# Optimization experiments

Measured on AMD Instinct MI355X. Metric: run time of the kernel, lower is better.

Reference implementation:

```python
import math
import jax, jax.numpy as jnp
from jax import lax

D_MODEL = 1024
BATCH = 32
SEQ = 256
DEPTH = 2
DEC_BATCH = 8
DEC_SEQ = 1024
PAST_LEN = 512

GRID_W = 64
HEAD_DIM = 64
Q_BLOCK = 128
EPS = 1e-6
ROPE_BASE = 10000.0

LRU_WIDTH = 256
LRU_BLOCKS = 4
LRU_BW = LRU_WIDTH // LRU_BLOCKS
LRU_C = 8.0
CONV_W = 4
CONV_LEFT = 2

GQA_Q_HEADS = 4
GQA_KV_HEADS = 2
GQA_WIDTH = GQA_Q_HEADS * HEAD_DIM
GQA_KV_WIDTH = GQA_KV_HEADS * HEAD_DIM

DIFF_HEADS = 4
DIFF_WIDTH = DIFF_HEADS * 2 * HEAD_DIM

D_MIX = LRU_WIDTH + GQA_WIDTH + DIFF_WIDTH
IN_SIZES = (LRU_WIDTH, LRU_WIDTH, GQA_WIDTH, GQA_KV_WIDTH, GQA_KV_WIDTH, GQA_WIDTH,
            DIFF_WIDTH, DIFF_WIDTH, DIFF_WIDTH, DIFF_WIDTH)
N_IN = sum(IN_SIZES)
IN_OFFSETS = tuple(sum(IN_SIZES[:i + 1]) for i in range(len(IN_SIZES) - 1))


def lambda_init(layer):
    return 0.8 - 0.6 * math.exp(-0.3 * layer)


def rms_norm(x, g):
    xf = x.astype(jnp.float32)
    y = xf * lax.rsqrt(jnp.mean(xf * xf, axis=-1, keepdims=True) + EPS)
    return (y * g.astype(jnp.float32)).astype(x.dtype)


def centred_dwconv(x, w, b):
    T = x.shape[1]
    xp = jnp.pad(x, ((0, 0), (CONV_LEFT, CONV_W - 1 - CONV_LEFT), (0, 0)))
    out = xp[:, 0:T] * w[0] + b
    for j in range(1, CONV_W):
        out = out + xp[:, j:j + T] * w[j]
    return out


def _rotate(x, ang):
    half = x.shape[-1] // 2
    x1, x2 = x[..., :half], x[..., half:]
    cos = jnp.cos(ang)[None, :, None, :]
    sin = jnp.sin(ang)[None, :, None, :]
    return jnp.concatenate([x1 * cos - x2 * sin, x2 * cos + x1 * sin], axis=-1)


def axial_rope(x, n_rows):
    d = x.shape[-1]
    quarter = d // 4
    inv = jnp.power(ROPE_BASE, -jnp.arange(quarter, dtype=jnp.float32) / quarter)
    row = jnp.repeat(jnp.arange(n_rows, dtype=jnp.float32), GRID_W)
    col = jnp.tile(jnp.arange(GRID_W, dtype=jnp.float32), n_rows)
    xf = x.astype(jnp.float32)
    half = d // 2
    out = jnp.concatenate([_rotate(xf[..., :half], row[:, None] * inv[None]),
                           _rotate(xf[..., half:], col[:, None] * inv[None])], axis=-1)
    return out.astype(x.dtype)


def gqa_attend(q, k, v):
    B, Tq, Hq, d = q.shape
    Hkv = k.shape[2]
    G = Hq // Hkv
    nb = Tq // Q_BLOCK
    scale = HEAD_DIM ** -0.5
    qb = q.reshape(B, nb, Q_BLOCK, Hkv, G, d).swapaxes(0, 1)

    def one(qblk):
        s = jnp.einsum('bqhgd,bkhd->bhgqk', qblk, k).astype(jnp.float32) * scale
        p = jax.nn.softmax(s, axis=-1).astype(v.dtype)
        return jnp.einsum('bhgqk,bkhd->bqhgd', p, v)

    o = lax.map(one, qb)
    return o.swapaxes(0, 1).reshape(B, Tq, Hq * v.shape[-1])


def diff_attend(q, k, v, lam):
    B, Tq, H, _, d = q.shape
    nb = Tq // Q_BLOCK
    scale = HEAD_DIM ** -0.5
    qb = q.reshape(B, nb, Q_BLOCK, H, 2, d).swapaxes(0, 1)

    def one(qblk):
        s = jnp.einsum('bqhcd,bkhcd->bhcqk', qblk, k).astype(jnp.float32) * scale
        p = jax.nn.softmax(s, axis=-1)
        w = p[:, :, 0] - lam * p[:, :, 1]
        return jnp.einsum('bhqk,bkhe->bqhe', w.astype(v.dtype), v)

    o = lax.map(one, qb)
    return o.swapaxes(0, 1).reshape(B, Tq, H, v.shape[-1])


def rglru_scan(u, wa, ba, wx, bx, lam, h0, reverse):
    B, T, W = u.shape
    ub = u.reshape(B, T, LRU_BLOCKS, LRU_BW)
    r = jax.nn.sigmoid(jnp.einsum('btnc,ncd->btnd', ub, wa).reshape(B, T, W) + ba)
    i = jax.nn.sigmoid(jnp.einsum('btnc,ncd->btnd', ub, wx).reshape(B, T, W) + bx)
    log_a = -LRU_C * r.astype(jnp.float32) * jax.nn.softplus(-lam.astype(jnp.float32))
    a = jnp.exp(log_a)
    inp = jnp.sqrt(-jnp.expm1(2.0 * log_a)) * (i * u).astype(jnp.float32)

    def step(h, xs):
        a_t, x_t = xs
        h = a_t * h + x_t
        return h, h

    hT, ys = lax.scan(step, h0.astype(jnp.float32),
                      (a.swapaxes(0, 1), inp.swapaxes(0, 1)), reverse=reverse)
    return ys.swapaxes(0, 1).astype(u.dtype), hT.astype(u.dtype)


def mixer(h, p, layer, ctx):
    B, T, _ = h.shape
    z = h @ p['w_in']
    (lru_x, lru_g, gq, gk, gv, gg, dq, dk, dv, dg) = jnp.split(z, IN_OFFSETS, axis=-1)

    u = centred_dwconv(lru_x, p['conv_w'], p['conv_b'])
    if ctx is None:
        h0 = jnp.zeros((B, 2, LRU_WIDTH), dtype=u.dtype)
    else:
        h0 = ctx[4]
    yf, hf = rglru_scan(u, p['wa'][0], p['ba'][0], p['wx'][0], p['bx'][0], p['lam'][0],
                        h0[:, 0], reverse=False)
    yb, hb = rglru_scan(u, p['wa'][1], p['ba'][1], p['wx'][1], p['bx'][1], p['lam'][1],
                        h0[:, 1], reverse=True)
    lru_out = (yf + yb) * jax.nn.silu(lru_g)
    lru_state = jnp.stack([hf, hb], axis=1)

    q = rms_norm(gq.reshape(B, T, GQA_Q_HEADS, HEAD_DIM), p['gqa_gq'])
    k = rms_norm(gk.reshape(B, T, GQA_KV_HEADS, HEAD_DIM), p['gqa_gk'])
    v = gv.reshape(B, T, GQA_KV_HEADS, HEAD_DIM)

    dqr = dq.reshape(B, T, DIFF_HEADS, 2, HEAD_DIM)
    dkr = dk.reshape(B, T, DIFF_HEADS, 2, HEAD_DIM)
    dvr = dv.reshape(B, T, DIFF_HEADS, 2 * HEAD_DIM)

    if ctx is None:
        k_all, v_all, dk_all, dv_all = k, v, dkr, dvr
    else:
        n_rows = T // GRID_W
        q = axial_rope(q, n_rows)
        k_all = jnp.concatenate([ctx[0], axial_rope(k, n_rows)], axis=1)
        v_all = jnp.concatenate([ctx[1], v], axis=1)
        dqr = axial_rope(dqr.reshape(B, T, 2 * DIFF_HEADS, HEAD_DIM), n_rows).reshape(dqr.shape)
        dk_rot = axial_rope(dkr.reshape(B, T, 2 * DIFF_HEADS, HEAD_DIM), n_rows).reshape(dkr.shape)
        dk_all = jnp.concatenate([ctx[2], dk_rot], axis=1)
        dv_all = jnp.concatenate([ctx[3], dvr], axis=1)

    gqa_out = gqa_attend(q, k_all, v_all) * jax.nn.silu(gg)

    dl = p['diff_lam'].astype(jnp.float32)
    lam_i = lambda_init(layer)
    lam = jnp.exp(jnp.sum(dl[0] * dl[1])) - jnp.exp(jnp.sum(dl[2] * dl[3])) + lam_i
    do = diff_attend(dqr, dk_all, dv_all, lam)
    do = rms_norm(do, p['diff_gsub']) * (1.0 - lam_i)
    diff_out = do.reshape(B, T, DIFF_WIDTH) * jax.nn.silu(dg)

    out = jnp.concatenate([lru_out, gqa_out, diff_out], axis=-1) @ p['w_out']
    return out, (k, v, dkr, dvr, lru_state)


def adaln_prenorm(x, cond, w_mod, b_mod, g_pre):
    mod = jax.nn.silu(cond) @ w_mod + b_mod
    shift, scale, gate = jnp.split(mod[:, None, :], 3, axis=-1)
    return rms_norm(x, g_pre) * (1.0 + scale) + shift, gate


def setup_inputs(seed: int = 0) -> dict:
    key = jax.random.key(seed)
    ks = jax.random.split(key, 32)
    f32 = jnp.float32
    nrm = lambda k, s: jax.random.normal(k, s, dtype=f32)
    a_init = jax.random.uniform(ks[20], (DEPTH, 2, LRU_WIDTH), dtype=f32, minval=0.9, maxval=0.999)
    s_init = a_init ** (1.0 / LRU_C)
    return {
        "x_prompt": nrm(ks[0], (BATCH, SEQ, D_MODEL)),
        "x_sample": nrm(ks[1], (DEC_BATCH, DEC_SEQ, D_MODEL)),
        "cache_gqa_k": nrm(ks[2], (DEC_BATCH, DEPTH, PAST_LEN, GQA_KV_HEADS, HEAD_DIM)),
        "cache_gqa_v": nrm(ks[3], (DEC_BATCH, DEPTH, PAST_LEN, GQA_KV_HEADS, HEAD_DIM)),
        "cache_diff_k": nrm(ks[4], (DEC_BATCH, DEPTH, PAST_LEN, DIFF_HEADS, 2, HEAD_DIM)),
        "cache_diff_v": nrm(ks[5], (DEC_BATCH, DEPTH, PAST_LEN, DIFF_HEADS, 2 * HEAD_DIM)),
        "state_lru": 0.5 * nrm(ks[6], (DEC_BATCH, DEPTH, 2, LRU_WIDTH)),
        "c": nrm(ks[7], (DEC_BATCH, D_MODEL)),
        "c_ctx": nrm(ks[8], (D_MODEL,)),
        "w_mod": 0.5 * D_MODEL ** -0.5 * nrm(ks[9], (DEPTH, D_MODEL, 3 * D_MODEL)),
        "b_mod": 0.02 * nrm(ks[10], (DEPTH, 3 * D_MODEL)),
        "g_pre": 1.0 + 0.02 * nrm(ks[11], (DEPTH, D_MODEL)),
        "g_post": 1.0 + 0.02 * nrm(ks[12], (DEPTH, D_MODEL)),
        "w_in": D_MODEL ** -0.5 * nrm(ks[13], (DEPTH, D_MODEL, N_IN)),
        "w_out": D_MIX ** -0.5 * nrm(ks[14], (DEPTH, D_MIX, D_MODEL)),
        "lru_conv_w": CONV_W ** -0.5 * nrm(ks[15], (DEPTH, CONV_W, LRU_WIDTH)),
        "lru_conv_b": 0.02 * nrm(ks[16], (DEPTH, LRU_WIDTH)),
        "lru_wa": LRU_BW ** -0.5 * nrm(ks[17], (DEPTH, 2, LRU_BLOCKS, LRU_BW, LRU_BW)),
        "lru_ba": 0.02 * nrm(ks[18], (DEPTH, 2, LRU_WIDTH)),
        "lru_wx": LRU_BW ** -0.5 * nrm(ks[19], (DEPTH, 2, LRU_BLOCKS, LRU_BW, LRU_BW)),
        "lru_bx": 0.02 * nrm(ks[21], (DEPTH, 2, LRU_WIDTH)),
        "lru_lambda": jnp.log(s_init) - jnp.log1p(-s_init),
        "gqa_gq": 1.0 + 0.02 * nrm(ks[22], (DEPTH, HEAD_DIM)),
        "gqa_gk": 1.0 + 0.02 * nrm(ks[23], (DEPTH, HEAD_DIM)),
        "diff_lam": 0.1 * nrm(ks[24], (DEPTH, 4, HEAD_DIM)),
        "diff_gsub": 1.0 + 0.02 * nrm(ks[25], (DEPTH, 2 * HEAD_DIM)),
    }


def reference(x_prompt, x_sample, cache_gqa_k, cache_gqa_v, cache_diff_k, cache_diff_v, state_lru,
              c, c_ctx, w_mod, b_mod, g_pre, g_post, w_in, w_out, lru_conv_w, lru_conv_b,
              lru_wa, lru_ba, lru_wx, lru_bx, lru_lambda, gqa_gq, gqa_gk, diff_lam, diff_gsub):
    def layer_params(l):
        return {'w_in': w_in[l], 'w_out': w_out[l], 'conv_w': lru_conv_w[l], 'conv_b': lru_conv_b[l],
                'wa': lru_wa[l], 'ba': lru_ba[l], 'wx': lru_wx[l], 'bx': lru_bx[l],
                'lam': lru_lambda[l], 'gqa_gq': gqa_gq[l], 'gqa_gk': gqa_gk[l],
                'diff_lam': diff_lam[l], 'diff_gsub': diff_gsub[l]}

    x = x_prompt
    gks, gvs, dks, dvs, sts = [], [], [], [], []
    for l in range(DEPTH):
        p = layer_params(l)
        h, gate = adaln_prenorm(x, c_ctx[None, :], w_mod[l], b_mod[l], g_pre[l])
        y, (gk, gv, dk, dv, st) = mixer(h, p, l, None)
        x = x + gate * rms_norm(y, g_post[l])
        gks.append(gk); gvs.append(gv); dks.append(dk); dvs.append(dv); sts.append(st)
    y_prompt = x

    x = x_sample
    for l in range(DEPTH):
        p = layer_params(l)
        h, gate = adaln_prenorm(x, c, w_mod[l], b_mod[l], g_pre[l])
        ctx = (cache_gqa_k[:, l], cache_gqa_v[:, l], cache_diff_k[:, l], cache_diff_v[:, l],
               state_lru[:, l])
        y, _ = mixer(h, p, l, ctx)
        x = x + gate * rms_norm(y, g_post[l])
    y_sample = x

    new_gqa_k = jnp.stack(gks, axis=1)
    new_gqa_v = jnp.stack(gvs, axis=1)
    new_diff_k = jnp.stack(dks, axis=1)
    new_diff_v = jnp.stack(dvs, axis=1)
    new_lru = jnp.stack(sts, axis=1)
    return (y_prompt, y_sample, new_gqa_k, new_gqa_v, new_diff_k, new_diff_v, new_lru)
```

## Files before the change

### kernel.hip

```cpp
#include <hip/hip_runtime.h>
#include <cstdio>
#include <cstdint>

#define DI __device__ __forceinline__
#define LAS __attribute__((address_space(3)))
typedef unsigned short bf16;
typedef short bf16x8 __attribute__((ext_vector_type(8)));
typedef short s16x4 __attribute__((ext_vector_type(4)));
typedef float f32x2 __attribute__((ext_vector_type(2)));
typedef float f32x4 __attribute__((ext_vector_type(4)));
typedef float f32x16 __attribute__((ext_vector_type(16)));
typedef unsigned u32x2 __attribute__((ext_vector_type(2)));
typedef unsigned u32x4 __attribute__((ext_vector_type(4)));

constexpr int DM = 1024, NIN = 3328, NTOK = 16384, NCTX = 8192;
constexpr int CTX_T = 256, LAT_T = 1024, LAT_TK = 1536;
constexpr float EPS = 1e-6f;
constexpr float QSCALE = 0.18033688011112042f;
constexpr int NTHREADS = 512;

constexpr size_t MiB = 1u << 20;
constexpr size_t WS_CTL = 0, CTL_BYTES = 64 * 1024;
constexpr size_t WS_MOD = 1 * MiB;
constexpr size_t WS_ROPE = 1 * MiB + 256 * 1024;
// ... 485 lines not shown
#pragma unroll
            for (int o = 1; o < 64; o <<= 1) ss += __shfl_xor(ss, o);
            const float rs = 1.0f / sqrtf(ss * (1.0f / 1024.0f) + EPS);
            const float* gate = mod + (size_t)(post_l * 9 + cidx) * 3072 + 2048; const float* gp = p.in[I_GPOST] + post_l * 1024;
#pragma unroll
            for (int j = 0; j < 4; ++j) { const f32x4 g4 = *(const f32x4*)(gate + 256 * j + 4 * c.lane), p4 = *(const f32x4*)(gp + 256 * j + 4 * c.lane);
                v[j] = v[j] + g4 * (y[j] * rs * p4);
                *(f32x4*)(p.out + (size_t)m * 1024 + 256 * j + 4 * c.lane) = v[j]; }
        }
        if (pre_l >= 0) {
            float ss = 0.f;
#pragma unroll
            for (int j = 0; j < 4; ++j) ss += (v[j][0] * v[j][0] + v[j][1] * v[j][1]) + (v[j][2] * v[j][2] + v[j][3] * v[j][3]);
#pragma unroll
            for (int o = 1; o < 64; o <<= 1) ss += __shfl_xor(ss, o);
            const float rs = 1.0f / sqrtf(ss * (1.0f / 1024.0f) + EPS);
            const float* sh = mod + (size_t)(pre_l * 9 + cidx) * 3072; const float* scl = sh + 1024; const float* gpre = p.in[I_GPRE] + pre_l * 1024;
#pragma unroll
            for (int j = 0; j < 4; ++j) { const f32x4 s4 = *(const f32x4*)(sh + 256 * j + 4 * c.lane), c4 = *(const f32x4*)(scl + 256 * j + 4 * c.lane), g4 = *(const f32x4*)(gpre + 256 * j + 4 * c.lane);
                const f32x4 h = (v[j] * rs * g4) * (c4 + 1.0f) + s4;
                u32x2 w; w.x = pk2(h[0], h[1]); w.y = pk2(h[2], h[3]);
                *(u32x2*)(H + (size_t)m * 1024 + 256 * j + 4 * c.lane) = w; }
        }
    }
}

DI void transpose_item(const float* W, int N, bf16* WT, int K, int k0, int n0, int R0, float* scr, int lane) {
#pragma unroll 8
    for (int i = 0; i < 32; ++i) { const int kk = 2 * i + (lane >> 5); scr[kk * 33 + (lane & 31)] = W[(size_t)(k0 + kk) * N + n0 + (lane & 31)]; }
    LDS_WAIT();
    const int cc = lane & 7;
#pragma unroll
    for (int j = 0; j < 4; ++j) { const int n = (lane >> 3) + 8 * j; const float* s = scr + (8 * cc) * 33 + n;
        u32x4 o; o.x = pk2(s[0 * 33], s[1 * 33]); o.y = pk2(s[2 * 33], s[3 * 33]); o.z = pk2(s[4 * 33], s[5 * 33]); o.w = pk2(s[6 * 33], s[7 * 33]);
        *(u32x4*)(WT + (size_t)(R0 + n) * K + k0 + 8 * cc) = o; }
    LDS_WAIT();
}
DI void convert_weights(const Params& p, const Ctx& c) {
    float* scr = (float*)(c.lds + c.wave * 16384);
    const int gw = c.bid * 8 + c.wave, NGW = c.G * 8;
    constexpr int I_IN = 16 * 104, I_OUT = 16 * 32, NITEMS = 2 * (I_IN + I_OUT);
    for (int it = gw; it < NITEMS; it += NGW) {
        int r = it; const int l = r / (I_IN + I_OUT); r -= l * (I_IN + I_OUT);
        if (r < I_IN) { const int kb = r / 104, nb = r % 104, n0 = 32 * nb, pn = n0 >> 8, within = n0 & 255, wc = within >> 6, bj = (within >> 5) & 1;
            transpose_item(p.in[I_WIN] + (size_t)l * 1024 * NIN, NIN, (bf16*)(p.ws + WS_WIN) + (size_t)l * NIN * 1024, 1024, 64 * kb, n0, 256 * pn + 128 * bj + 32 * wc, scr, c.lane);
        } else { r -= I_IN; const int kb = r / 32, nb = r % 32;
            transpose_item(p.in[I_WOUT] + (size_t)l * 1024 * 1024, 1024, (bf16*)(p.ws + WS_WOUT) + (size_t)l * 1024 * 1024, 1024, 64 * kb, 32 * nb, 32 * nb, scr, c.lane); }
    }
    bf16* wg = (bf16*)(p.ws + WS_WG);
    for (int i = c.bid * NTHREADS + c.tid; i < 2 * 2 * 2 * 4 * 4096; i += c.G * NTHREADS) {
        const int cc = i & 63, d = (i >> 6) & 63, n = (i >> 12) & 3, gate = (i >> 14) & 1, dir = (i >> 15) & 1, l = i >> 16;
        const float v = (gate ? p.in[I_WX] : p.in[I_WA])[(size_t)(((l * 2 + dir) * 4 + n) * 64 + cc) * 64 + d];
        wg[i] = (bf16)(pk2(v, 0.f) & 0xffffu);
    }
}
DI void convert_caches(const Params& p, const Ctx& c, int l) {
    const int gt = c.bid * NTHREADS + c.tid, NGT = c.G * NTHREADS;
    {
        const float* src = p.in[I_CGK]; bf16* dst = (bf16*)(p.ws + WS_KGL);
        for (int i = gt; i < 8 * 2 * 512 * 16; i += NGT) { const int d4 = i & 15, key = (i >> 4) & 511, kvh = (i >> 13) & 1, b = i >> 14;
            const f32x4 v = *(const f32x4*)(src + ((size_t)(b * 2 + l) * 512 + key) * 128 + kvh * 64 + 4 * d4);
            u32x2 w; w.x = pk2(v[0], v[1]); w.y = pk2(v[2], v[3]); *(u32x2*)(dst + ((size_t)(b * 2 + kvh) * 1536 + key) * 64 + 4 * d4) = w; }
    }
    {
        const float* src = p.in[I_CDK]; bf16* dst = (bf16*)(p.ws + WS_KDL);
        for (int i = gt; i < 8 * 8 * 512 * 16; i += NGT) { const int d4 = i & 15, key = (i >> 4) & 511, idx = (i >> 13) & 7, b = i >> 16;
            const f32x4 v = *(const f32x4*)(src + ((size_t)(b * 2 + l) * 512 + key) * 512 + idx * 64 + 4 * d4);
            u32x2 w; w.x = pk2(v[0], v[1]); w.y = pk2(v[2], v[3]); *(u32x2*)(dst + ((size_t)(b * 8 + idx) * 1536 + key) * 64 + 4 * d4) = w; }
    }
    {
        const float* src = p.in[I_CGV]; bf16* dst = (bf16*)(p.ws + WS_VGL);
        for (int i = gt; i < 8 * 2 * 128 * 64; i += NGT) { const int dv = i & 63, k4 = (i >> 6) & 127, kvh = (i >> 13) & 1, b = i >> 14;
            const float* s = src + ((size_t)(b * 2 + l) * 512 + 4 * k4) * 128 + kvh * 64 + dv;
            u32x2 w; w.x = pk2(s[0], s[128]); w.y = pk2(s[256], s[384]); *(u32x2*)(dst + ((size_t)(b * 2 + kvh) * 64 + dv) * 1536 + 4 * k4) = w; }
    }
    {
        const float* src = p.in[I_CDV]; bf16* dst = (bf16*)(p.ws + WS_VDL);
        for (int i = gt; i < 8 * 4 * 128 * 128; i += NGT) { const int dv = i & 127, k4 = (i >> 7) & 127, h = (i >> 14) & 3, b = i >> 16;
            const float* s = src + ((size_t)(b * 2 + l) * 512 + 4 * k4) * 512 + h * 128 + dv;
            u32x2 w; w.x = pk2(s[0], s[512]); w.y = pk2(s[1024], s[1536]); *(u32x2*)(dst + ((size_t)(b * 4 + h) * 128 + dv) * 1536 + 4 * k4) = w; }
    }
}

DI void phase_lru_gates(const Params& p, const Ctx& c, int l) {
    float* U = (float*)(c.lds + c.wave * 8704);
    const int n = c.wave & 3, dir = c.wave >> 2, r = c.lane & 31, h = c.lane >> 5;
    const bf16* wg = (const bf16*)(p.ws + WS_WG) + (size_t)(((l * 2 + dir) * 2) * 4 + n) * 4096;
    bf16x8 Bf[2][2][4];
#pragma unroll
    for (int g2 = 0; g2 < 2; ++g2)
#pragma unroll
        for (int dt = 0; dt < 2; ++dt)
#pragma unroll
            for (int ks = 0; ks < 4; ++ks) Bf[g2][dt][ks] = *(const bf16x8*)(wg + (size_t)g2 * 4 * 4096 + (32 * dt + r) * 64 + 16 * ks + 8 * h);
    float ba[2], bx[2], cd[2];
#pragma unroll
    for (int dt = 0; dt < 2; ++dt) { const int ch = (l * 2 + dir) * 256 + 64 * n + 32 * dt + r;
        ba[dt] = p.in[I_BA][ch]; bx[dt] = p.in[I_BX][ch]; cd[dt] = -8.0f * log1pf(expf(-p.in[I_LAM][ch])); }
    const int chl = 64 * n + c.lane;
    const float w0 = p.in[I_CONVW][(l * 4 + 0) * 256 + chl], w1 = p.in[I_CONVW][(l * 4 + 1) * 256 + chl], w2 = p.in[I_CONVW][(l * 4 + 2) * 256 + chl], w3 = p.in[I_CONVW][(l * 4 + 3) * 256 + chl];
    const float cb = p.in[I_CONVB][l * 256 + chl];
    const float* LX = (const float*)(p.ws + WS_LX);
    float* Ab = (float*)(p.ws + WS_R1) + (size_t)dir * NTOK * 256;
    float* Xb = (float*)(p.ws + WS_R1) + (size_t)(2 + dir) * NTOK * 256;
    for (int tile = c.bid; tile < 512; tile += c.G) {
        const int tok0 = tile * 32;
        int seq0, T;
        if (tok0 < NCTX) { seq0 = tok0 & ~255; T = 256; } else { seq0 = NCTX + ((tok0 - NCTX) & ~1023); T = 1024; }
        const int t0 = tok0 - seq0;
        float xw[35];
#pragma unroll
        for (int i = 0; i < 35; ++i) { const int t = t0 - 2 + i; xw[i] = (t >= 0 && t < T) ? LX[(size_t)(seq0 + t) * 256 + chl] : 0.f; }
#pragma unroll
        for (int tt = 0; tt < 32; ++tt) U[tt * 68 + c.lane] = cb + w0 * xw[tt] + w1 * xw[tt + 1] + w2 * xw[tt + 2] + w3 * xw[tt + 3];
        LDS_WAIT();
        bf16x8 Af[4];
#pragma unroll
        for (int ks = 0; ks < 4; ++ks) { const f32x4 a0 = *(const f32x4*)(U + r * 68 + 16 * ks + 8 * h), a1 = *(const f32x4*)(U + r * 68 + 16 * ks + 8 * h + 4);
            u32x4 w; w.x = pk2(a0[0], a0[1]); w.y = pk2(a0[2], a0[3]); w.z = pk2(a1[0], a1[1]); w.w = pk2(a1[2], a1[3]); Af[ks] = __builtin_bit_cast(bf16x8, w); }
        f32x16 acc[2][2];
#pragma unroll
        for (int g2 = 0; g2 < 2; ++g2)
#pragma unroll
            for (int dt = 0; dt < 2; ++dt) {
#pragma unroll
                for (int i = 0; i < 16; ++i) acc[g2][dt][i] = 0.f;
#pragma unroll
                for (int ks = 0; ks < 4; ++ks) acc[g2][dt] = MFMA32(Af[ks], Bf[g2][dt][ks], acc[g2][dt]);
            }
#pragma unroll
        for (int dt = 0; dt < 2; ++dt)
#pragma unroll
            for (int i = 0; i < 16; ++i) {
                const int tt = (i & 3) + 8 * (i >> 2) + 4 * h, d = 32 * dt + r;
                const float uu = U[tt * 68 + d];
                const float rr = sigm_f(acc[0][dt][i] + ba[dt]), ii = sigm_f(acc[1][dt][i] + bx[dt]);
                const float la = rr * cd[dt];
                const float a = __expf(la), om = -expm1f(2.0f * la);
                const size_t o = (size_t)(tok0 + tt) * 256 + 64 * n + d;
                Ab[o] = a; Xb[o] = sqrtf(om) * ii * uu;
            }
        LDS_WAIT();
    }
}

DI void scan_unit(const Params& p, const Ctx& c, int l, int sidx) {
    const bool lat = sidx < 8; const int b = lat ? sidx : sidx - 8, T = lat ? 1024 : 256, tok0 = lat ? NCTX + b * 1024 : b * 256;
    const int n = c.wave & 3, dir = c.wave >> 2, ch = 64 * n + c.lane;
    const float* __restrict__ A = (const float*)(p.ws + WS_R1) + (size_t)dir * NTOK * 256 + (size_t)tok0 * 256 + ch;
    const float* __restrict__ X = (const float*)(p.ws + WS_R1) + (size_t)(2 + dir) * NTOK * 256 + (size_t)tok0 * 256 + ch;
    float* __restrict__ Yo = (float*)(p.ws + (dir ? WS_YB : WS_YF)) + (size_t)tok0 * 256 + ch;
    float hst = lat ? p.in[I_SLRU][((b * 2 + l) * 2 + dir) * 256 + ch] : 0.f;
    float a0[8], x0[8], a1[8], x1[8];
    const int nb = T / 8;
#define SCAN_T(k) (dir ? (T - 1 - (k)) : (k))
#pragma unroll
    for (int i = 0; i < 8; ++i) { const int t = SCAN_T(i); a0[i] = A[(size_t)t * 256]; x0[i] = X[(size_t)t * 256]; }
    for (int blk = 0; blk < nb; blk += 2) {
#pragma unroll
        for (int i = 0; i < 8; ++i) { const int t = SCAN_T((blk + 1) * 8 + i); a1[i] = A[(size_t)t * 256]; x1[i] = X[(size_t)t * 256]; }
#pragma unroll
        for (int i = 0; i < 8; ++i) { const int t = SCAN_T(blk * 8 + i); hst = a0[i] * hst + x0[i]; Yo[(size_t)t * 256] = hst; }
        if (blk + 2 < nb) {
#pragma unroll
            for (int i = 0; i < 8; ++i) { const int t = SCAN_T((blk + 2) * 8 + i); a0[i] = A[(size_t)t * 256]; x0[i] = X[(size_t)t * 256]; }
        }
#pragma unroll
        for (int i = 0; i < 8; ++i) { const int t = SCAN_T((blk + 1) * 8 + i); hst = a1[i] * hst + x1[i]; Yo[(size_t)t * 256] = hst; }
    }
#undef SCAN_T
    if (!lat) p.out[OUT_LRU + (size_t)((b * 2 + l) * 2 + dir) * 256 + ch] = hst;
    VM_WAIT();
    __builtin_amdgcn_fence(__ATOMIC_RELEASE, "workgroup");
    __syncthreads();
    __builtin_amdgcn_fence(__ATOMIC_ACQUIRE, "agent");
    const float* YF = (const float*)(p.ws + WS_YF); const float* YB = (const float*)(p.ws + WS_YB);
    const bf16* GS = (const bf16*)(p.ws + WS_GS); bf16* MIX = (bf16*)(p.ws + WS_HM);
    for (int i = c.tid; i < T * 64; i += NTHREADS) { const int tok = tok0 + (i >> 6), c4 = (i & 63) * 4;
        const f32x4 yf = *(const f32x4*)(YF + (size_t)tok * 256 + c4), yb = *(const f32x4*)(YB + (size_t)tok * 256 + c4);
        const u32x2 g = *(const u32x2*)(GS + (size_t)tok * 1024 + c4);
        u32x2 w; w.x = pk2((yf[0] + yb[0]) * bflo(g.x), (yf[1] + yb[1]) * bfhi(g.x)); w.y = pk2((yf[2] + yb[2]) * bflo(g.y), (yf[3] + yb[3]) * bfhi(g.y));
        *(u32x2*)(MIX + (size_t)tok * 1024 + c4) = w; }
}

constexpr int AT_KB = 9216, AT_VOFF = 18432, AT_BUF = 36864;
template <int DV>
DI void attn_unit(const Params& p, const Ctx& c, int l, bool lat, int b, int hd, int qb) {
    constexpr int NK = DV == 128 ? 2 : 1, NV = DV / 64, NDT = DV / 32;
    const int Tk = lat ? LAT_TK : CTX_T;
    const int tokb = lat ? NCTX + b * LAT_T + qb * 128 : b * CTX_T + qb * 128;
    const int side = c.wave >> 2, wq = c.wave & 3, r = c.lane & 31, h = c.lane >> 5;
    const int tok = tokb + 32 * wq + r;
    const bf16* Qp = DV == 64 ? (const bf16*)(p.ws + WS_QG) + (size_t)tok * 256 + 64 * (2 * hd + side) : (const bf16*)(p.ws + WS_QD) + (size_t)tok * 512 + 64 * (2 * hd + side);
    const bf16* Kb[NK];
    const bf16* Vb;
    if (DV == 64) { Kb[0] = lat ? (const bf16*)(p.ws + WS_KGL) + (size_t)(b * 2 + hd) * 1536 * 64 : (const bf16*)(p.ws + WS_KGC) + (size_t)(b * 2 + hd) * 256 * 64;
        Vb = lat ? (const bf16*)(p.ws + WS_VGL) + (size_t)(b * 2 + hd) * 64 * 1536 : (const bf16*)(p.ws + WS_VGC) + (size_t)(b * 2 + hd) * 64 * 256; }
    else {
#pragma unroll
        for (int s = 0; s < NK; ++s) Kb[s] = lat ? (const bf16*)(p.ws + WS_KDL) + (size_t)(b * 8 + 2 * hd + s) * 1536 * 64 : (const bf16*)(p.ws + WS_KDC) + (size_t)(b * 8 + 2 * hd + s) * 256 * 64;
        Vb = lat ? (const bf16*)(p.ws + WS_VDL) + (size_t)(b * 4 + hd) * 128 * 1536 : (const bf16*)(p.ws + WS_VDC) + (size_t)(b * 4 + hd) * 128 * 256; }
    bf16x8 qf[4];
#pragma unroll
    for (int ks = 0; ks < 4; ++ks) qf[ks] = *(const bf16x8*)(Qp + 16 * ks + 8 * h);
    const int srow = c.tid >> 3, sch = c.tid & 7;
    u32x4 kreg[NK], vreg[NV];
    unsigned char* lds = c.lds;
#define STAGE_LOAD(k0_) do { const int k0__ = (k0_); \
        _Pragma("unroll") for (int s_ = 0; s_ < NK; ++s_) kreg[s_] = *(const u32x4*)(Kb[s_] + (size_t)(k0__ + srow) * 64 + 8 * sch); \
        _Pragma("unroll") for (int v_ = 0; v_ < NV; ++v_) vreg[v_] = *(const u32x4*)(Vb + (size_t)(srow + 64 * v_) * Tk + k0__ + 8 * sch); } while (0)
#define STAGE_WRITE(buf_) do { unsigned char* B_ = lds + (buf_) * AT_BUF; \
        _Pragma("unroll") for (int s_ = 0; s_ < NK; ++s_) *(u32x4*)(B_ + s_ * AT_KB + srow * 144 + sch * 16) = kreg[s_]; \
        _Pragma("unroll") for (int v_ = 0; v_ < NV; ++v_) { unsigned char* d_ = B_ + AT_VOFF + (srow + 64 * v_) * 136 + sch * 16; \
            u32x2 lo_, hi_; lo_.x = vreg[v_].x; lo_.y = vreg[v_].y; hi_.x = vreg[v_].z; hi_.y = vreg[v_].w; *(u32x2*)d_ = lo_; *(u32x2*)(d_ + 8) = hi_; } } while (0)
    f32x16 o[NDT];
#pragma unroll
    for (int dt = 0; dt < NDT; ++dt)
#pragma unroll
        for (int i = 0; i < 16; ++i) o[dt][i] = 0.f;
    float mrun = -INFINITY, lrun = 0.f;
    const int nt = Tk / 64;
    STAGE_LOAD(0); STAGE_WRITE(0);
    __syncthreads();
    for (int j = 0; j < nt; ++j) {
        if (j + 1 < nt) STAGE_LOAD((j + 1) * 64);
        const unsigned char* B = lds + (j & 1) * AT_BUF;
        const unsigned char* Kt = B + (DV == 128 ? side * AT_KB : 0);
        const unsigned char* Vt = B + AT_VOFF;
        f32x16 s[2];
#pragma unroll
        for (int kb = 0; kb < 2; ++kb) {
#pragma unroll
            for (int i = 0; i < 16; ++i) s[kb][i] = 0.f;
#pragma unroll
            for (int ks = 0; ks < 4; ++ks) { const bf16x8 kf = *(const bf16x8*)(Kt + (32 * kb + r) * 144 + (16 * ks + 8 * h) * 2); s[kb] = MFMA32(kf, qf[ks], s[kb]); }
        }
        float mx = s[0][0];
#pragma unroll
        for (int i = 1; i < 16; ++i) mx = fmaxf(mx, s[0][i]);
#pragma unroll
        for (int i = 0; i < 16; ++i) mx = fmaxf(mx, s[1][i]);
        mx = fmaxf(mx, __shfl_xor(mx, 32));
        const float mnew = fmaxf(mrun, mx), alpha = __builtin_amdgcn_exp2f(mrun - mnew);
        mrun = mnew;
        float ls = 0.f;
#pragma unroll
        for (int kb = 0; kb < 2; ++kb)
#pragma unroll
            for (int i = 0; i < 16; ++i) { const float e = __builtin_amdgcn_exp2f(s[kb][i] - mnew); s[kb][i] = e; ls += e; }
        lrun = lrun * alpha + ls;
#pragma unroll
        for (int dt = 0; dt < NDT; ++dt)
#pragma unroll
            for (int i = 0; i < 16; ++i) o[dt][i] *= alpha;
#pragma unroll
        for (int kb = 0; kb < 2; ++kb)
#pragma unroll
            for (int s2 = 0; s2 < 2; ++s2) {
                u32x4 pw; pw.x = pk2(s[kb][8 * s2 + 0], s[kb][8 * s2 + 1]); pw.y = pk2(s[kb][8 * s2 + 2], s[kb][8 * s2 + 3]); pw.z = pk2(s[kb][8 * s2 + 4], s[kb][8 * s2 + 5]); pw.w = pk2(s[kb][8 * s2 + 6], s[kb][8 * s2 + 7]);
                const bf16x8 pf = __builtin_bit_cast(bf16x8, pw);
#pragma unroll
                for (int dt = 0; dt < NDT; ++dt) { const unsigned char* va = Vt + (32 * dt + r) * 136 + (32 * kb + 16 * s2 + 4 * h) * 2;
                    const s16x4 lo = *(const s16x4*)va, hi = *(const s16x4*)(va + 16);
                    const bf16x8 vf = __builtin_shufflevector(lo, hi, 0, 1, 2, 3, 4, 5, 6, 7);
                    o[dt] = MFMA32(vf, pf, o[dt]); }
            }
        if (j + 1 < nt) STAGE_WRITE((j + 1) & 1);
        __syncthreads();
    }
    const float ltot = lrun + __shfl_xor(lrun, 32), inv = 1.0f / ltot;
#pragma unroll
    for (int dt = 0; dt < NDT; ++dt)
#pragma unroll
        for (int i = 0; i < 16; ++i) o[dt][i] *= inv;
    const bf16* GS = (const bf16*)(p.ws + WS_GS); bf16* MIX = (bf16*)(p.ws + WS_HM);
    if (DV == 64) {
        const int colb = 256 + 64 * (2 * hd + side);
#pragma unroll
        for (int dt = 0; dt < NDT; ++dt)
#pragma unroll
            for (int g4 = 0; g4 < 4; ++g4) { const int col = colb + 32 * dt + 8 * g4 + 4 * h;
                const u32x2 g = *(const u32x2*)(GS + (size_t)tok * 1024 + col);
                u32x2 w; w.x = pk2(o[dt][4 * g4] * bflo(g.x), o[dt][4 * g4 + 1] * bfhi(g.x)); w.y = pk2(o[dt][4 * g4 + 2] * bflo(g.y), o[dt][4 * g4 + 3] * bfhi(g.y));
                *(u32x2*)(MIX + (size_t)tok * 1024 + col) = w; }
    } else {
        float* Xc = (float*)lds;
        if (side == 1) {
#pragma unroll
            for (int dt = 0; dt < NDT; ++dt)
#pragma unroll
                for (int i = 0; i < 16; ++i) Xc[((wq * NDT + dt) * 16 + i) * 64 + c.lane] = o[dt][i];
        }
        __syncthreads();
        if (side == 0) {
            const float lam = ((const float*)(p.ws + WS_MISC))[l];
            const float oml = l == 0 ? 0.8f : (1.0f - 0.35550906759096934f);
            float ss = 0.f;
#pragma unroll
            for (int dt = 0; dt < NDT; ++dt)
#pragma unroll
                for (int i = 0; i < 16; ++i) { const float v = o[dt][i] - lam * Xc[((wq * NDT + dt) * 16 + i) * 64 + c.lane]; o[dt][i] = v; ss += v * v; }
            ss += __shfl_xor(ss, 32);
            const float rs = oml / sqrtf(ss * (1.0f / 128.0f) + EPS);
            const float* gsub = p.in[I_GSUB] + l * 128;
#pragma unroll
            for (int dt = 0; dt < NDT; ++dt)
#pragma unroll
                for (int g4 = 0; g4 < 4; ++g4) { const int dv = 32 * dt + 8 * g4 + 4 * h, col = 512 + 128 * hd + dv;
                    const u32x2 g = *(const u32x2*)(GS + (size_t)tok * 1024 + col); const f32x4 gb = *(const f32x4*)(gsub + dv);
                    u32x2 w; w.x = pk2(o[dt][4 * g4] * rs * gb[0] * bflo(g.x), o[dt][4 * g4 + 1] * rs * gb[1] * bfhi(g.x)); w.y = pk2(o[dt][4 * g4 + 2] * rs * gb[2] * bflo(g.y), o[dt][4 * g4 + 3] * rs * gb[3] * bfhi(g.y));
                    *(u32x2*)(MIX + (size_t)tok * 1024 + col) = w; }
        }
        __syncthreads();
    }
}

#undef STAGE_LOAD
#undef STAGE_WRITE
constexpr int Q_SCAN = 40, Q_LD = Q_SCAN + 256, Q_LG = Q_LD + 128, Q_CD = Q_LG + 256, Q_CG = Q_CD + 128;
DI void phase_queue(const Params& p, const Ctx& c, int l) {
    unsigned* head = (unsigned*)(p.ws + WS_CTL) + CW_QUEUE + 64 * l;
    volatile LAS unsigned* bc = (volatile LAS unsigned*)((LAS unsigned char*)c.lds + LDS_CTRL + 64);
    for (;;) {
        if (c.tid == 0) *bc = __hip_atomic_fetch_add(head, 1u, __ATOMIC_RELAXED, __HIP_MEMORY_SCOPE_AGENT);
        __syncthreads();
        const int u = (int)*bc;
        __syncthreads();
        if (u >= Q_CG) break;
        if (u < Q_SCAN) scan_unit(p, c, l, u);
        else if (u < Q_LD) { const int i = u - Q_SCAN; attn_unit<128>(p, c, l, true, i >> 5, (i >> 3) & 3, i & 7); }
        else if (u < Q_LG) { const int i = u - Q_LD; attn_unit<64>(p, c, l, true, i >> 4, (i >> 3) & 1, i & 7); }
        else if (u < Q_CD) { const int i = u - Q_LG; attn_unit<128>(p, c, l, false, i >> 3, (i >> 1) & 3, i & 1); }
        else { const int i = u - Q_CD; attn_unit<64>(p, c, l, false, i >> 2, (i >> 1) & 1, i & 1); }
    }
}

constexpr int N_PHASES = 12;
#ifndef MK_SPLIT
#define MK_SPLIT 0
#endif
__global__ void __launch_bounds__(NTHREADS, 2) hybrid_fwd(Params p) {
    __shared__ __attribute__((aligned(16))) unsigned char smem[LDS_BYTES];
    Ctx c; c.tid = threadIdx.x; c.lane = c.tid & 63; c.wave = __builtin_amdgcn_readfirstlane(c.tid >> 6); c.G = gridDim.x; c.bid = blockIdx.x; c.lds = smem;
    LAS unsigned char* lds3 = (LAS unsigned char*)smem;
    if (c.tid < 64) ((LAS unsigned*)(lds3 + LDS_CTRL))[c.tid] = 0u;
    __syncthreads();
    unsigned* ctl = (unsigned*)(p.ws + WS_CTL);
    XcdBarrier bar; bar.bar = ctl + CW_BAR; bar.x = 0; bar.st = nullptr;
    if (p.ph_hi - p.ph_lo > 1) bar = xcd_barrier_post(ctl + CW_BAR, (volatile LAS unsigned*)(lds3 + LDS_CTRL));
#define IN(k) (p.ph_lo <= (k) && (k) < p.ph_hi)
#define SEAM(k) do { if (IN(k) && IN((k) + 1)) xcd_barrier(bar); } while (0)
    if (IN(0)) phase_mod(p, c);
    SEAM(0);
    if (IN(1)) { rows_pass(p, c, -1, 0); convert_weights(p, c); convert_caches(p, c, 0); }
    SEAM(1);
#define LAYER(l, base) \
    if (IN(base)) { \
        pg8::Gemm g{(const pg8::bf16_t*)(p.ws + WS_HM), (const pg8::bf16_t*)(p.ws + WS_WIN) + (size_t)(l) * NIN * 1024, NTOK, NIN, 1024}; \
        pg8::StaticOrder S; S.init(NTOK, NIN, c.G, c.bid); \
        pg8::EpiIn E{l, p.out, p.ws, p.in[I_GQ] + (l) * 64, p.in[I_GK] + (l) * 64}; \
        pg8::gemm_phase<pg8::EpiIn, pg8::StaticOrder, true, true>(lds3, g, S, E); } \
    SEAM(base); \
    if (IN(base + 1)) phase_lru_gates(p, c, l); \
    SEAM(base + 1); \
    if (IN(base + 2)) phase_queue(p, c, l); \
    SEAM(base + 2); \
    if (IN(base + 3)) { \
        pg8::Gemm g{(const pg8::bf16_t*)(p.ws + WS_HM), (const pg8::bf16_t*)(p.ws + WS_WOUT) + (size_t)(l) * 1024 * 1024, NTOK, 1024, 1024}; \
        pg8::StaticOrder S; S.init(NTOK, 1024, c.G, c.bid); \
        pg8::EpiY E{(float*)(p.ws + WS_R1)}; \
        pg8::gemm_phase<pg8::EpiY, pg8::StaticOrder, true, true>(lds3, g, S, E); } \
    SEAM(base + 3); \
    if (IN(base + 4)) { rows_pass(p, c, l, (l) == 0 ? 1 : -1); if ((l) == 0) convert_caches(p, c, 1); } \
    SEAM(base + 4);
    LAYER(0, 2)
    LAYER(1, 7)
#undef LAYER
#undef SEAM
#undef IN
}

extern "C" void kernel_launch(void* const* d_in, const int* in_sizes, int n_in, void* d_out, int out_size, void* d_ws, size_t ws_size, hipStream_t stream) {
    static int grid = 0;
    if (grid == 0) {
        if (n_in != 26 || ws_size < WS_END) { fprintf(stderr, "kernel_launch: expected 26 inputs and >= %zu bytes of workspace (got %d, %zu); nothing launched\n", (size_t)WS_END, n_in, ws_size); grid = -1; return; }
        int dev = 0, cus = 0, per_cu = 0;
        if (hipGetDevice(&dev) != hipSuccess || hipDeviceGetAttribute(&cus, hipDeviceAttributeMultiprocessorCount, dev) != hipSuccess) { grid = -1; return; }
        if (false) { fprintf(stderr, "kernel_launch: hipFuncSetAttribute failed\n"); grid = -1; return; }
        if (hipOccupancyMaxActiveBlocksPerMultiprocessor(&per_cu, (const void*)hybrid_fwd, NTHREADS, 0) != hipSuccess || per_cu < 1) { fprintf(stderr, "kernel_launch: occupancy query says %d workgroups per CU; nothing launched\n", per_cu); (void)hipGetLastError(); grid = -1; return; }
        grid = cus;
    }
    if (grid < 0) return;
    (void)hipMemsetAsync((char*)d_ws + WS_CTL, 0, CTL_BYTES, stream);
    Params p{};
    for (int i = 0; i < 26; ++i) p.in[i] = (const float*)d_in[i];
    p.out = (float*)d_out; p.ws = (unsigned char*)d_ws;
#if MK_SPLIT
    for (int ph = 0; ph < N_PHASES; ++ph) { p.ph_lo = ph; p.ph_hi = ph + 1; hipLaunchKernelGGL(hybrid_fwd, dim3(grid), dim3(NTHREADS), 0, stream, p); }
#else
    p.ph_lo = 0; p.ph_hi = N_PHASES;
    hipLaunchKernelGGL(hybrid_fwd, dim3(grid), dim3(NTHREADS), 0, stream, p);
#endif
}
```

Baseline: 944.8 us.

## Parallelise LRU scan via tile summaries, simplify softmax rescaling, repack V LDS layout

The gate phase now computes per-32-token tile local scans, storing local outputs, cumulative decay products and per-tile (P, Y) summaries. The scan queue then only combines tile summaries serially and applies carry-in in parallel, using 128 units instead of 40 long sequential scans. The attention inner loop skips the online-softmax rescale unless the running max grows past a threshold, and changes the V LDS layout so each value fragment is one 16-byte read. Several debug macros for duplicating phases are also added. The lazy rescale relies on scores staying bounded, which could affect precision for extreme inputs.

```diff
diff --git a/kernel.hip b/kernel.hip
--- a/kernel.hip
+++ b/kernel.hip
@@ -591,6 +591,37 @@
     }
 }
 
+template <bool REV>
+DI void tile_scan(float (&a)[16], float (&x)[16], int h, float& Pt, float& Yt) {
+    float A[4], B[4];
+#pragma unroll
+    for (int g = 0; g < 4; ++g) {
+        float y, pp;
+        if (!REV) { y = x[4 * g]; pp = a[4 * g];
+#pragma unroll
+            for (int i = 1; i < 4; ++i) { const float ai = a[4 * g + i]; y = ai * y + x[4 * g + i]; pp = ai * pp; x[4 * g + i] = y; a[4 * g + i] = pp; } }
+        else { y = x[4 * g + 3]; pp = a[4 * g + 3];
+#pragma unroll
+            for (int i = 2; i >= 0; --i) { const float ai = a[4 * g + i]; y = ai * y + x[4 * g + i]; pp = ai * pp; x[4 * g + i] = y; a[4 * g + i] = pp; } }
+        A[g] = pp; B[g] = y;
+    }
+    float pA[4], pB[4];
+#pragma unroll
+    for (int g = 0; g < 4; ++g) { pA[g] = __shfl_xor(A[g], 32); pB[g] = __shfl_xor(B[g], 32); }
+    float cin = 0.f, Pin = 1.f, cown[4] = {0.f, 0.f, 0.f, 0.f}, pown[4] = {1.f, 1.f, 1.f, 1.f};
+#pragma unroll
+    for (int s = 0; s < 8; ++s) { const int sc = REV ? 7 - s : s, g = sc >> 1, hh = sc & 1;
+        const bool mine = (hh == h);
+        const float As = mine ? A[g] : pA[g], Bs = mine ? B[g] : pB[g];
+        cown[g] = mine ? cin : cown[g]; pown[g] = mine ? Pin : pown[g];
+        cin = Bs + As * cin; Pin = As * Pin; }
+#pragma unroll
+    for (int g = 0; g < 4; ++g)
+#pragma unroll
+        for (int i = 0; i < 4; ++i) { x[4 * g + i] = x[4 * g + i] + a[4 * g + i] * cown[g]; a[4 * g + i] = a[4 * g + i] * pown[g]; }
+    Pt = Pin; Yt = cin;
+}
+
 DI void phase_lru_gates(const Params& p, const Ctx& c, int l) {
     float* U = (float*)(c.lds + c.wave * 8704);
     const int n = c.wave & 3, dir = c.wave >> 2, r = c.lane & 31, h = c.lane >> 5;
@@ -610,8 +641,9 @@
     const float w0 = p.in[I_CONVW][(l * 4 + 0) * 256 + chl], w1 = p.in[I_CONVW][(l * 4 + 1) * 256 + chl], w2 = p.in[I_CONVW][(l * 4 + 2) * 256 + chl], w3 = p.in[I_CONVW][(l * 4 + 3) * 256 + chl];
     const float cb = p.in[I_CONVB][l * 256 + chl];
     const float* LX = (const float*)(p.ws + WS_LX);
-    float* Ab = (float*)(p.ws + WS_R1) + (size_t)dir * NTOK * 256;
-    float* Xb = (float*)(p.ws + WS_R1) + (size_t)(2 + dir) * NTOK * 256;
+    float* Yl = (float*)(p.ws + WS_R1) + (size_t)dir * NTOK * 256;
+    float* Pp = (float*)(p.ws + WS_R1) + (size_t)(2 + dir) * NTOK * 256;
+    float* Sm = (float*)(p.ws + WS_YF);
     for (int tile = c.bid; tile < 512; tile += c.G) {
         const int tok0 = tile * 32;
         int seq0, T;
@@ -638,63 +670,65 @@
                 for (int ks = 0; ks < 4; ++ks) acc[g2][dt] = MFMA32(Af[ks], Bf[g2][dt][ks], acc[g2][dt]);
             }
 #pragma unroll
-        for (int dt = 0; dt < 2; ++dt)
+        for (int dt = 0; dt < 2; ++dt) {
+            float av[16], xv[16];
 #pragma unroll
             for (int i = 0; i < 16; ++i) {
                 const int tt = (i & 3) + 8 * (i >> 2) + 4 * h, d = 32 * dt + r;
                 const float uu = U[tt * 68 + d];
-                const float rr = sigm_f(acc[0][dt][i] + ba[dt]), ii = sigm_f(acc[1][dt][i] + bx[dt]);
-                const float la = rr * cd[dt];
-                const float a = __expf(la), om = -expm1f(2.0f * la);
-                const size_t o = (size_t)(tok0 + tt) * 256 + 64 * n + d;
-                Ab[o] = a; Xb[o] = sqrtf(om) * ii * uu;
+                const float rr = __builtin_amdgcn_rcpf(1.0f + __expf(-(acc[0][dt][i] + ba[dt]))), ii = __builtin_amdgcn_rcpf(1.0f + __expf(-(acc[1][dt][i] + bx[dt])));
+                const float a = __expf(rr * cd[dt]);
+                av[i] = a; xv[i] = sqrtf(fmaf(-a, a, 1.0f)) * ii * uu;
             }
+            float Pt, Yt;
+            if (dir == 0) tile_scan<false>(av, xv, h, Pt, Yt); else tile_scan<true>(av, xv, h, Pt, Yt);
+#pragma unroll
+            for (int i = 0; i < 16; ++i) { const int tt = (i & 3) + 8 * (i >> 2) + 4 * h;
+                const size_t o = (size_t)(tok0 + tt) * 256 + 64 * n + 32 * dt + r;
+                Yl[o] = xv[i]; Pp[o] = av[i]; }
+            if (h == 0) { f32x2 sm; sm.x = Pt; sm.y = Yt; *(f32x2*)(Sm + ((size_t)(dir * 512 + tile) * 256 + 64 * n + 32 * dt + r) * 2) = sm; }
+        }
         LDS_WAIT();
     }
 }
 
-DI void scan_unit(const Params& p, const Ctx& c, int l, int sidx) {
-    const bool lat = sidx < 8; const int b = lat ? sidx : sidx - 8, T = lat ? 1024 : 256, tok0 = lat ? NCTX + b * 1024 : b * 256;
-    const int n = c.wave & 3, dir = c.wave >> 2, ch = 64 * n + c.lane;
-    const float* __restrict__ A = (const float*)(p.ws + WS_R1) + (size_t)dir * NTOK * 256 + (size_t)tok0 * 256 + ch;
-    const float* __restrict__ X = (const float*)(p.ws + WS_R1) + (size_t)(2 + dir) * NTOK * 256 + (size_t)tok0 * 256 + ch;
-    float* __restrict__ Yo = (float*)(p.ws + (dir ? WS_YB : WS_YF)) + (size_t)tok0 * 256 + ch;
-    float hst = lat ? p.in[I_SLRU][((b * 2 + l) * 2 + dir) * 256 + ch] : 0.f;
-    float a0[8], x0[8], a1[8], x1[8];
-    const int nb = T / 8;
-#define SCAN_T(k) (dir ? (T - 1 - (k)) : (k))
-#pragma unroll
-    for (int i = 0; i < 8; ++i) { const int t = SCAN_T(i); a0[i] = A[(size_t)t * 256]; x0[i] = X[(size_t)t * 256]; }
-    for (int blk = 0; blk < nb; blk += 2) {
-#pragma unroll
-        for (int i = 0; i < 8; ++i) { const int t = SCAN_T((blk + 1) * 8 + i); a1[i] = A[(size_t)t * 256]; x1[i] = X[(size_t)t * 256]; }
-#pragma unroll
-        for (int i = 0; i < 8; ++i) { const int t = SCAN_T(blk * 8 + i); hst = a0[i] * hst + x0[i]; Yo[(size_t)t * 256] = hst; }
-        if (blk + 2 < nb) {
-#pragma unroll
-            for (int i = 0; i < 8; ++i) { const int t = SCAN_T((blk + 2) * 8 + i); a0[i] = A[(size_t)t * 256]; x0[i] = X[(size_t)t * 256]; }
-        }
-#pragma unroll
-        for (int i = 0; i < 8; ++i) { const int t = SCAN_T((blk + 1) * 8 + i); hst = a1[i] * hst + x1[i]; Yo[(size_t)t * 256] = hst; }
-    }
-#undef SCAN_T
-    if (!lat) p.out[OUT_LRU + (size_t)((b * 2 + l) * 2 + dir) * 256 + ch] = hst;
-    VM_WAIT();
-    __builtin_amdgcn_fence(__ATOMIC_RELEASE, "workgroup");
+DI void scan_unit(const Params& p, const Ctx& c_, int l, int u) {
+    Ctx c = c_; asm volatile("" : "+v"(c.tid)); c.lane = c.tid & 63;
+    const bool lat = u >= 64; const int b = lat ? ((u - 64) >> 3) : (u >> 1), NT = lat ? 32 : 8, tile0 = lat ? 256 + b * 32 : b * 8, lt0 = 4 * u - tile0;
+    float* HIN = (float*)c.lds;
+    {
+        const int dir = c.tid >> 8, ch = c.tid & 255;
+        const float* Sm = (const float*)(p.ws + WS_YF) + ((size_t)(dir * 512 + tile0) * 256 + ch) * 2;
+        float hst = lat ? p.in[I_SLRU][((b * 2 + l) * 2 + dir) * 256 + ch] : 0.f;
+        for (int k0 = 0; k0 < NT; k0 += 8) {
+            f32x2 sm[8];
+#pragma unroll
+            for (int i = 0; i < 8; ++i) { const int k = dir ? NT - 1 - (k0 + i) : k0 + i; sm[i] = *(const f32x2*)(Sm + (size_t)k * 512); }
+#pragma unroll
+            for (int i = 0; i < 8; ++i) { const int k = dir ? NT - 1 - (k0 + i) : k0 + i;
+                if (k >= lt0 && k < lt0 + 4) HIN[(dir * 4 + (k - lt0)) * 256 + ch] = hst;
+                hst = sm[i].y + sm[i].x * hst; }
+        }
+        if (!lat && (u & 1) == 0) p.out[OUT_LRU + (size_t)((b * 2 + l) * 2 + dir) * 256 + ch] = hst;
+    }
     __syncthreads();
-    __builtin_amdgcn_fence(__ATOMIC_ACQUIRE, "agent");
-    const float* YF = (const float*)(p.ws + WS_YF); const float* YB = (const float*)(p.ws + WS_YB);
+    const float* R1 = (const float*)(p.ws + WS_R1);
     const bf16* GS = (const bf16*)(p.ws + WS_GS); bf16* MIX = (bf16*)(p.ws + WS_HM);
-    for (int i = c.tid; i < T * 64; i += NTHREADS) { const int tok = tok0 + (i >> 6), c4 = (i & 63) * 4;
-        const f32x4 yf = *(const f32x4*)(YF + (size_t)tok * 256 + c4), yb = *(const f32x4*)(YB + (size_t)tok * 256 + c4);
-        const u32x2 g = *(const u32x2*)(GS + (size_t)tok * 1024 + c4);
-        u32x2 w; w.x = pk2((yf[0] + yb[0]) * bflo(g.x), (yf[1] + yb[1]) * bfhi(g.x)); w.y = pk2((yf[2] + yb[2]) * bflo(g.y), (yf[3] + yb[3]) * bfhi(g.y));
-        *(u32x2*)(MIX + (size_t)tok * 1024 + c4) = w; }
+#pragma unroll 4
+    for (int it = 0; it < 16; ++it) { const int idx = it * NTHREADS + c.tid, tokl = idx >> 6, c4 = (idx & 63) * 4, tl = tokl >> 5; const size_t o = (size_t)(128 * u + tokl) * 256 + c4;
+        const f32x4 ylf = *(const f32x4*)(R1 + o), ylb = *(const f32x4*)(R1 + (size_t)NTOK * 256 + o), ppf = *(const f32x4*)(R1 + (size_t)2 * NTOK * 256 + o), ppb = *(const f32x4*)(R1 + (size_t)3 * NTOK * 256 + o);
+        const f32x4 hf = *(const f32x4*)(HIN + tl * 256 + c4), hb = *(const f32x4*)(HIN + (4 + tl) * 256 + c4);
+        const u32x2 g = *(const u32x2*)(GS + (size_t)(128 * u + tokl) * 1024 + c4);
+        const f32x4 y = (ylf + ppf * hf) + (ylb + ppb * hb);
+        u32x2 w; w.x = pk2(y[0] * bflo(g.x), y[1] * bfhi(g.x)); w.y = pk2(y[2] * bflo(g.y), y[3] * bfhi(g.y));
+        *(u32x2*)(MIX + (size_t)(128 * u + tokl) * 1024 + c4) = w; }
+    __syncthreads();
 }
 
 constexpr int AT_KB = 9216, AT_VOFF = 18432, AT_BUF = 36864;
 template <int DV>
-DI void attn_unit(const Params& p, const Ctx& c, int l, bool lat, int b, int hd, int qb) {
+DI void attn_unit(const Params& p, const Ctx& c_, int l, bool lat, int b, int hd, int qb) {
+    Ctx c = c_; asm volatile("" : "+v"(c.tid)); c.lane = c.tid & 63;
     constexpr int NK = DV == 128 ? 2 : 1, NV = DV / 64, NDT = DV / 32;
     const int Tk = lat ? LAT_TK : CTX_T;
     const int tokb = lat ? NCTX + b * LAT_T + qb * 128 : b * CTX_T + qb * 128;
@@ -720,14 +754,14 @@
         _Pragma("unroll") for (int v_ = 0; v_ < NV; ++v_) vreg[v_] = *(const u32x4*)(Vb + (size_t)(srow + 64 * v_) * Tk + k0__ + 8 * sch); } while (0)
 #define STAGE_WRITE(buf_) do { unsigned char* B_ = lds + (buf_) * AT_BUF; \
         _Pragma("unroll") for (int s_ = 0; s_ < NK; ++s_) *(u32x4*)(B_ + s_ * AT_KB + srow * 144 + sch * 16) = kreg[s_]; \
-        _Pragma("unroll") for (int v_ = 0; v_ < NV; ++v_) { unsigned char* d_ = B_ + AT_VOFF + (srow + 64 * v_) * 136 + sch * 16; \
-            u32x2 lo_, hi_; lo_.x = vreg[v_].x; lo_.y = vreg[v_].y; hi_.x = vreg[v_].z; hi_.y = vreg[v_].w; *(u32x2*)d_ = lo_; *(u32x2*)(d_ + 8) = hi_; } } while (0)
+        _Pragma("unroll") for (int v_ = 0; v_ < NV; ++v_) { unsigned char* d_ = B_ + AT_VOFF + (srow + 64 * v_) * 144 + (sch >> 1) * 32 + (sch & 1) * 8; \
+            u32x2 lo_, hi_; lo_.x = vreg[v_].x; lo_.y = vreg[v_].y; hi_.x = vreg[v_].z; hi_.y = vreg[v_].w; *(u32x2*)d_ = lo_; *(u32x2*)(d_ + 16) = hi_; } } while (0)
     f32x16 o[NDT];
 #pragma unroll
     for (int dt = 0; dt < NDT; ++dt)
 #pragma unroll
         for (int i = 0; i < 16; ++i) o[dt][i] = 0.f;
-    float mrun = -INFINITY, lrun = 0.f;
+    float mrun = 0.f, lrun = 0.f;
     const int nt = Tk / 64;
     STAGE_LOAD(0); STAGE_WRITE(0);
     __syncthreads();
@@ -737,31 +771,37 @@
         const unsigned char* Kt = B + (DV == 128 ? side * AT_KB : 0);
         const unsigned char* Vt = B + AT_VOFF;
         f32x16 s[2];
+        const float sinit = j == 0 ? 0.f : -mrun;
 #pragma unroll
         for (int kb = 0; kb < 2; ++kb) {
 #pragma unroll
-            for (int i = 0; i < 16; ++i) s[kb][i] = 0.f;
+            for (int i = 0; i < 16; ++i) s[kb][i] = sinit;
 #pragma unroll
             for (int ks = 0; ks < 4; ++ks) { const bf16x8 kf = *(const bf16x8*)(Kt + (32 * kb + r) * 144 + (16 * ks + 8 * h) * 2); s[kb] = MFMA32(kf, qf[ks], s[kb]); }
         }
-        float mx = s[0][0];
-#pragma unroll
-        for (int i = 1; i < 16; ++i) mx = fmaxf(mx, s[0][i]);
-#pragma unroll
-        for (int i = 0; i < 16; ++i) mx = fmaxf(mx, s[1][i]);
+        float mx = fmaxf(s[0][0], s[1][0]);
+#pragma unroll
+        for (int i = 1; i < 16; ++i) mx = fmaxf(fmaxf(mx, s[0][i]), s[1][i]);
         mx = fmaxf(mx, __shfl_xor(mx, 32));
-        const float mnew = fmaxf(mrun, mx), alpha = __builtin_amdgcn_exp2f(mrun - mnew);
-        mrun = mnew;
+        if (j == 0 || !__all(mx <= 8.0f)) {
+            const float d = j == 0 ? mx : fmaxf(mx, 0.f), alpha = __builtin_amdgcn_exp2f(-d);
+            mrun = j == 0 ? d : mrun + d;
+            lrun *= alpha;
+#pragma unroll
+            for (int kb = 0; kb < 2; ++kb)
+#pragma unroll
+                for (int i = 0; i < 16; ++i) s[kb][i] -= d;
+#pragma unroll
+            for (int dt = 0; dt < NDT; ++dt)
+#pragma unroll
+                for (int i = 0; i < 16; ++i) o[dt][i] *= alpha;
+        }
         float ls = 0.f;
 #pragma unroll
         for (int kb = 0; kb < 2; ++kb)
 #pragma unroll
-            for (int i = 0; i < 16; ++i) { const float e = __builtin_amdgcn_exp2f(s[kb][i] - mnew); s[kb][i] = e; ls += e; }
-        lrun = lrun * alpha + ls;
-#pragma unroll
-        for (int dt = 0; dt < NDT; ++dt)
-#pragma unroll
-            for (int i = 0; i < 16; ++i) o[dt][i] *= alpha;
+            for (int i = 0; i < 16; ++i) { const float e = __builtin_amdgcn_exp2f(s[kb][i]); s[kb][i] = e; ls += e; }
+        lrun += ls;
 #pragma unroll
         for (int kb = 0; kb < 2; ++kb)
 #pragma unroll
@@ -769,9 +809,7 @@
                 u32x4 pw; pw.x = pk2(s[kb][8 * s2 + 0], s[kb][8 * s2 + 1]); pw.y = pk2(s[kb][8 * s2 + 2], s[kb][8 * s2 + 3]); pw.z = pk2(s[kb][8 * s2 + 4], s[kb][8 * s2 + 5]); pw.w = pk2(s[kb][8 * s2 + 6], s[kb][8 * s2 + 7]);
                 const bf16x8 pf = __builtin_bit_cast(bf16x8, pw);
 #pragma unroll
-                for (int dt = 0; dt < NDT; ++dt) { const unsigned char* va = Vt + (32 * dt + r) * 136 + (32 * kb + 16 * s2 + 4 * h) * 2;
-                    const s16x4 lo = *(const s16x4*)va, hi = *(const s16x4*)(va + 16);
-                    const bf16x8 vf = __builtin_shufflevector(lo, hi, 0, 1, 2, 3, 4, 5, 6, 7);
+                for (int dt = 0; dt < NDT; ++dt) { const bf16x8 vf = *(const bf16x8*)(Vt + (32 * dt + r) * 144 + (32 * kb + 16 * s2) * 2 + 16 * h);
                     o[dt] = MFMA32(vf, pf, o[dt]); }
             }
         if (j + 1 < nt) STAGE_WRITE((j + 1) & 1);
@@ -826,9 +864,9 @@
 
 #undef STAGE_LOAD
 #undef STAGE_WRITE
-constexpr int Q_SCAN = 40, Q_LD = Q_SCAN + 256, Q_LG = Q_LD + 128, Q_CD = Q_LG + 256, Q_CG = Q_CD + 128;
-DI void phase_queue(const Params& p, const Ctx& c, int l) {
-    unsigned* head = (unsigned*)(p.ws + WS_CTL) + CW_QUEUE + 64 * l;
+constexpr int Q_SCAN = 128, Q_LD = Q_SCAN + 256, Q_LG = Q_LD + 128, Q_CD = Q_LG + 256, Q_CG = Q_CD + 128;
+DI void phase_queue(const Params& p, const Ctx& c, int l, int hsel) {
+    unsigned* head = (unsigned*)(p.ws + WS_CTL) + CW_QUEUE + 64 * (l + hsel);
     volatile LAS unsigned* bc = (volatile LAS unsigned*)((LAS unsigned char*)c.lds + LDS_CTRL + 64);
     for (;;) {
         if (c.tid == 0) *bc = __hip_atomic_fetch_add(head, 1u, __ATOMIC_RELAXED, __HIP_MEMORY_SCOPE_AGENT);
@@ -836,7 +874,7 @@
         const int u = (int)*bc;
         __syncthreads();
         if (u >= Q_CG) break;
-        if (u < Q_SCAN) scan_unit(p, c, l, u);
+        if (u < Q_SCAN) { if (hsel == 0) scan_unit(p, c, l, u); }
         else if (u < Q_LD) { const int i = u - Q_SCAN; attn_unit<128>(p, c, l, true, i >> 5, (i >> 3) & 3, i & 7); }
         else if (u < Q_LG) { const int i = u - Q_LD; attn_unit<64>(p, c, l, true, i >> 4, (i >> 3) & 1, i & 7); }
         else if (u < Q_CD) { const int i = u - Q_LG; attn_unit<128>(p, c, l, false, i >> 3, (i >> 1) & 3, i & 1); }
@@ -859,27 +897,71 @@
     if (p.ph_hi - p.ph_lo > 1) bar = xcd_barrier_post(ctl + CW_BAR, (volatile LAS unsigned*)(lds3 + LDS_CTRL));
 #define IN(k) (p.ph_lo <= (k) && (k) < p.ph_hi)
 #define SEAM(k) do { if (IN(k) && IN((k) + 1)) xcd_barrier(bar); } while (0)
+#if defined(DUP_P0)
+    phase_mod(p, c); xcd_barrier(bar);
+#endif
     if (IN(0)) phase_mod(p, c);
     SEAM(0);
+#if defined(DUP_P1)
+    rows_pass(p, c, -1, 0); convert_weights(p, c); convert_caches(p, c, 0); xcd_barrier(bar);
+#endif
+#if defined(DUP_P1A)
+    rows_pass(p, c, -1, 0); xcd_barrier(bar);
+#endif
+#if defined(DUP_P1B)
+    convert_weights(p, c); xcd_barrier(bar);
+#endif
     if (IN(1)) { rows_pass(p, c, -1, 0); convert_weights(p, c); convert_caches(p, c, 0); }
     SEAM(1);
-#define LAYER(l, base) \
-    if (IN(base)) { \
+#define RUN_INPROJ(l) { \
         pg8::Gemm g{(const pg8::bf16_t*)(p.ws + WS_HM), (const pg8::bf16_t*)(p.ws + WS_WIN) + (size_t)(l) * NIN * 1024, NTOK, NIN, 1024}; \
         pg8::StaticOrder S; S.init(NTOK, NIN, c.G, c.bid); \
         pg8::EpiIn E{l, p.out, p.ws, p.in[I_GQ] + (l) * 64, p.in[I_GK] + (l) * 64}; \
-        pg8::gemm_phase<pg8::EpiIn, pg8::StaticOrder, true, true>(lds3, g, S, E); } \
-    SEAM(base); \
-    if (IN(base + 1)) phase_lru_gates(p, c, l); \
-    SEAM(base + 1); \
-    if (IN(base + 2)) phase_queue(p, c, l); \
-    SEAM(base + 2); \
-    if (IN(base + 3)) { \
+        pg8::gemm_phase<pg8::EpiIn, pg8::StaticOrder, true, true>(lds3, g, S, E); }
+#define RUN_OUTPROJ(l) { \
         pg8::Gemm g{(const pg8::bf16_t*)(p.ws + WS_HM), (const pg8::bf16_t*)(p.ws + WS_WOUT) + (size_t)(l) * 1024 * 1024, NTOK, 1024, 1024}; \
         pg8::StaticOrder S; S.init(NTOK, 1024, c.G, c.bid); \
         pg8::EpiY E{(float*)(p.ws + WS_R1)}; \
-        pg8::gemm_phase<pg8::EpiY, pg8::StaticOrder, true, true>(lds3, g, S, E); } \
+        pg8::gemm_phase<pg8::EpiY, pg8::StaticOrder, true, true>(lds3, g, S, E); }
+#if defined(DUP_INPROJ)
+#define DUPI(l) RUN_INPROJ(l) xcd_barrier(bar);
+#else
+#define DUPI(l)
+#endif
+#if defined(DUP_GATES)
+#define DUPG(l) phase_lru_gates(p, c, l); xcd_barrier(bar);
+#else
+#define DUPG(l)
+#endif
+#if defined(DUP_QUEUE)
+#define DUPQ(l) phase_queue(p, c, l, 2); xcd_barrier(bar);
+#else
+#define DUPQ(l)
+#endif
+#if defined(DUP_OUTPROJ)
+#define DUPO(l) RUN_OUTPROJ(l) xcd_barrier(bar);
+#else
+#define DUPO(l)
+#endif
+#if defined(DUP_ROWS)
+#define DUPR(l) if ((l) == 0) { rows_pass(p, c, 0, 1); xcd_barrier(bar); }
+#else
+#define DUPR(l)
+#endif
+#define LAYER(l, base) \
+    DUPI(l) \
+    if (IN(base)) RUN_INPROJ(l) \
+    SEAM(base); \
+    DUPG(l) \
+    if (IN(base + 1)) phase_lru_gates(p, c, l); \
+    SEAM(base + 1); \
+    DUPQ(l) \
+    if (IN(base + 2)) phase_queue(p, c, l, 0); \
+    SEAM(base + 2); \
+    DUPO(l) \
+    if (IN(base + 3)) RUN_OUTPROJ(l) \
     SEAM(base + 3); \
+    DUPR(l) \
     if (IN(base + 4)) { rows_pass(p, c, l, (l) == 0 ? 1 : -1); if ((l) == 0) convert_caches(p, c, 1); } \
     SEAM(base + 4);
     LAYER(0, 2)
```

Result: faster. 822.0 us (-13.0%).
